# Performance work log

Hardware: AMD Instinct MI355X
Metric: run time of the kernel (lower is better)

The kernel has to match this reference:

```python
import math
import jax, jax.numpy as jnp
from jax import lax

D_MODEL = 1024
BATCH = 2
SEQ = 8192
DEPTH = 1
DEC_BATCH = 128
DEC_SEQ = 1
PAST_LEN = 2048

HEAD_DIM_A = 64
N_HEADS_A = 6
D_A = N_HEADS_A * HEAD_DIM_A
D_B = D_MODEL - D_A
N_HEADS_B = 4
HEAD_DIM_B = D_B // N_HEADS_B
DILATED_BRANCHES = ((128, 1), (512, 4), (2048, 16))
WINDOW_MAX = 2048
N_BUCKETS = 32
REL_MAX_DIST = 2048
CONV_W = 4
MLSTM_CHUNK = 128
D_FF = 4 * D_MODEL
N_GATES = 2 * N_HEADS_B
D_IN = 3 * D_A + 2 * D_B + N_GATES
SPLITS = [D_A, 2 * D_A, 3 * D_A, 3 * D_A + D_B, 3 * D_A + 2 * D_B]
EPS = 1e-6
NEG = -1e30


def rmsnorm(x, g):
    xf = x.astype(jnp.float32)
    y = xf * lax.rsqrt(jnp.mean(xf * xf, axis=-1, keepdims=True) + EPS)
    return (y * g.astype(jnp.float32)).astype(x.dtype)


def t5_bucket(dist):
    max_exact = N_BUCKETS // 2
    df = jnp.maximum(dist, 1).astype(jnp.float32)
    large = max_exact + (jnp.log(df / max_exact) / math.log(REL_MAX_DIST / max_exact)
                         * (N_BUCKETS - max_exact)).astype(jnp.int32)
    large = jnp.minimum(large, N_BUCKETS - 1)
    return jnp.where(dist < max_exact, dist, large)


def dilated_prompt(q, k, v, rel_bias, window, dil):
    B, S, H, E = q.shape
    nk = window // dil
    blk = nk
    unit = blk * dil
    s_pad = -(-S // unit) * unit
    nb = s_pad // unit
    padw = ((0, 0), (0, s_pad - S), (0, 0), (0, 0))

    def to_blocks(t):
        return jnp.pad(t, padw).reshape(B, nb, blk, dil, H, E)

    def with_prev(t):
        prev = jnp.pad(t, ((0, 0), (1, 0), (0, 0), (0, 0), (0, 0), (0, 0)))[:, :-1]
        return jnp.concatenate([prev, t], axis=2)

    qb = to_blocks(q)
    kc = with_prev(to_blocks(k))
    vc = with_prev(to_blocks(v))
    qi = jnp.arange(blk)[:, None]
    ki = jnp.arange(2 * blk)[None, :]
    j = qi + blk - ki
    band = (j >= 0) & (j <= nk)
    blk_idx = jnp.arange(nb)[:, None, None]
    mask = band[None] & (blk_idx * blk + ki[None] - blk >= 0)
    bias = rel_bias[t5_bucket(jnp.clip(j, 0, None) * dil)].astype(jnp.float32)
    bias = bias.transpose(2, 0, 1)
    scale = 1.0 / math.sqrt(E)
    s = jnp.einsum('bnqrhe,bnkrhe->bnrhqk', qb, kc).astype(jnp.float32) * scale + bias
    s = jnp.where(mask[None, :, None, None], s, NEG)
    lse = jax.nn.logsumexp(s, axis=-1)
    p = jnp.exp(s - lse[..., None]).astype(v.dtype)
    o = jnp.einsum('bnrhqk,bnkrhe->bnqrhe', p, vc).reshape(B, s_pad, H, E)[:, :S]
    lse = lse.transpose(0, 1, 4, 2, 3).reshape(B, s_pad, H)[:, :S]
    return o, lse


def dilated_step(q, k_all, v_all, rel_bias, window, dil):
    B, T, H, E = q.shape
    P = k_all.shape[1] - T
    nk = window // dil
    j = jnp.arange(nk + 1)
    idx = P + jnp.arange(T)[:, None] - j[None, :] * dil
    valid = idx >= 0
    idx = jnp.maximum(idx, 0)
    kg = k_all[:, idx]
    vg = v_all[:, idx]
    bias = rel_bias[t5_bucket(j * dil)].astype(jnp.float32).T
    scale = 1.0 / math.sqrt(E)
    s = jnp.einsum('bthe,btjhe->bthj', q, kg).astype(jnp.float32) * scale + bias
    s = jnp.where(valid[None, :, None, :], s, NEG)
    lse = jax.nn.logsumexp(s, axis=-1)
    p = jnp.exp(s - lse[..., None]).astype(v_all.dtype)
    o = jnp.einsum('bthj,btjhe->bthe', p, vg)
    return o, lse


def combine_branches(branches):
    o = jnp.stack([b[0] for b in branches])
    lse = jnp.stack([b[1] for b in branches])
    w = jax.nn.softmax(lse, axis=0).astype(o.dtype)
    return jnp.einsum('gbsh,gbshe->bshe', w, o)


def causal_conv(x, buf, w, b):
    S = x.shape[1]
    xp = jnp.concatenate([buf.astype(x.dtype), x], axis=1)
    y = b + sum(xp[:, i:i + S] * w[i] for i in range(CONV_W))
    return y, xp[:, -(CONV_W - 1):]


def mlstm_cell(q, k, v, i_pre, f_pre, C0, n0, m0):
    B, S, H, E = q.shape
    L = min(MLSTM_CHUNK, S)
    s_pad = -(-S // L) * L
    nc = s_pad // L
    pad = s_pad - S
    f32 = jnp.float32

    def chunks4(t):
        t = jnp.pad(t.astype(f32), ((0, 0), (0, pad), (0, 0), (0, 0)))
        return t.reshape(B, nc, L, H, E).transpose(1, 0, 3, 2, 4)

    def chunks3(t, fill):
        t = jnp.pad(t.astype(f32), ((0, 0), (0, pad), (0, 0)), constant_values=fill)
        return t.reshape(B, nc, L, H).transpose(1, 0, 3, 2)

    logf = jax.nn.log_sigmoid(f_pre.astype(f32))
    xs = (chunks4(q), chunks4(k), chunks4(v), chunks3(i_pre, NEG), chunks3(logf, 0.0))
    causal = jnp.tril(jnp.ones((L, L), dtype=bool))

    def step(carry, inp):
        C, n, m = carry
        qc, kc, vc, ic, fc = inp
        a = jnp.cumsum(fc, axis=-1)
        g = a + m[..., None]
        D = jnp.where(causal, a[..., :, None] - a[..., None, :] + ic[..., None, :], NEG)
        m_t = jnp.maximum(g, jnp.max(D, axis=-1))
        w_state = jnp.exp(g - m_t)
        A = jnp.einsum('bhte,bhse->bhts', qc, kc) * jnp.exp(D - m_t[..., None])
        num = (w_state[..., None] * jnp.einsum('bhvk,bhtk->bhtv', C, qc)
               + jnp.einsum('bhts,bhsv->bhtv', A, vc))
        den = w_state * jnp.einsum('bhk,bhtk->bht', n, qc) + jnp.sum(A, axis=-1)
        h = num / jnp.maximum(jnp.abs(den), jnp.exp(-m_t))[..., None]
        b_tot = a[..., -1]
        wl = b_tot[..., None] - a + ic
        m_new = jnp.maximum(b_tot + m, jnp.max(wl, axis=-1))
        wk = jnp.exp(wl - m_new[..., None])
        decay = jnp.exp(b_tot + m - m_new)
        C_new = decay[..., None, None] * C + jnp.einsum('bhs,bhsv,bhsk->bhvk', wk, vc, kc)
        n_new = decay[..., None] * n + jnp.einsum('bhs,bhsk->bhk', wk, kc)
        return (C_new, n_new, m_new), h

    (C, n, m), hs = lax.scan(step, (C0.astype(f32), n0.astype(f32), m0.astype(f32)), xs)
    h = hs.transpose(1, 0, 3, 2, 4).reshape(B, s_pad, H, E)[:, :S]
    return h, C, n, m


def hybrid_layer(x, win_k, win_v, conv_buf, C0, n0, m0, rel_bias,
                 norm1_g, w_in, gate_bias, conv_w, conv_b, wq_head, wk_head,
                 attn_out_g, mh_norm_g, skip, w_out, norm2_g, w_ff1, w_ff2):
    B, S, _ = x.shape
    h = rmsnorm(x, norm1_g)
    z = h @ w_in
    qa, ka, va, xb, ob, gates = jnp.split(z, SPLITS, axis=-1)
    qa = qa.reshape(B, S, N_HEADS_A, HEAD_DIM_A)
    ka = ka.reshape(B, S, N_HEADS_A, HEAD_DIM_A)
    va = va.reshape(B, S, N_HEADS_A, HEAD_DIM_A)

    if win_k is None:
        branches = [dilated_prompt(qa, ka, va, rel_bias, w, d) for (w, d) in DILATED_BRANCHES]
        P = min(WINDOW_MAX, S)
        new_k = ka[:, S - P:]
        new_v = va[:, S - P:]
    else:
        P = win_k.shape[1]
        k_all = jnp.concatenate([win_k.astype(ka.dtype), ka], axis=1)
        v_all = jnp.concatenate([win_v.astype(va.dtype), va], axis=1)
        branches = [dilated_step(qa, k_all, v_all, rel_bias, w, d) for (w, d) in DILATED_BRANCHES]
        new_k = k_all[:, -P:]
        new_v = v_all[:, -P:]
    out_a = rmsnorm(combine_branches(branches).reshape(B, S, D_A), attn_out_g)

    c, new_conv = causal_conv(xb, conv_buf, conv_w, conv_b)
    c_act = jax.nn.silu(c)
    c_h = c_act.reshape(B, S, N_HEADS_B, HEAD_DIM_B)
    qb = jnp.einsum('bshd,hde->bshe', c_h, wq_head)
    kb = jnp.einsum('bshd,hde->bshe', c_h, wk_head) * (1.0 / math.sqrt(HEAD_DIM_B))
    vb = xb.reshape(B, S, N_HEADS_B, HEAD_DIM_B)
    gates = gates + gate_bias
    i_pre, f_pre = gates[..., :N_HEADS_B], gates[..., N_HEADS_B:]
    hb, C, n, m = mlstm_cell(qb, kb, vb, i_pre, f_pre, C0, n0, m0)
    hb = hb * lax.rsqrt(jnp.mean(hb * hb, axis=-1, keepdims=True) + EPS)
    hb = hb.reshape(B, S, D_B) * mh_norm_g.astype(jnp.float32)
    out_b = jax.nn.sigmoid(ob) * (hb.astype(x.dtype) + skip * c_act)

    x = x + jnp.concatenate([out_a, out_b], axis=-1) @ w_out
    h2 = rmsnorm(x, norm2_g)
    x = x + jnp.square(jax.nn.relu(h2 @ w_ff1)) @ w_ff2
    return x, (new_k, new_v, new_conv, C, n, m)


def setup_inputs(seed: int = 0) -> dict:
    key = jax.random.key(seed)
    ks = jax.random.split(key, 32)
    nrm = jax.random.normal
    f32 = jnp.float32
    win_buf = min(WINDOW_MAX, PAST_LEN)
    gate_bias = jnp.concatenate([
        0.1 * nrm(ks[20], (DEPTH, N_HEADS_B), f32),
        jax.random.uniform(ks[21], (DEPTH, N_HEADS_B), f32, 3.0, 6.0)], axis=-1)
    return {
        "x_prompt": nrm(ks[0], (BATCH, SEQ, D_MODEL), f32),
        "x_sample": nrm(ks[1], (DEC_BATCH, DEC_SEQ, D_MODEL), f32),
        "cache_win_k": nrm(ks[2], (DEPTH, DEC_BATCH, win_buf, N_HEADS_A, HEAD_DIM_A), f32),
        "cache_win_v": nrm(ks[3], (DEPTH, DEC_BATCH, win_buf, N_HEADS_A, HEAD_DIM_A), f32),
        "state_conv": nrm(ks[4], (DEPTH, DEC_BATCH, CONV_W - 1, D_B), f32),
        "state_C": 0.1 * nrm(ks[5], (DEPTH, DEC_BATCH, N_HEADS_B, HEAD_DIM_B, HEAD_DIM_B), f32),
        "state_n": 0.5 * nrm(ks[6], (DEPTH, DEC_BATCH, N_HEADS_B, HEAD_DIM_B), f32),
        "state_m": nrm(ks[7], (DEPTH, DEC_BATCH, N_HEADS_B), f32),
        "rel_bias": 0.5 * nrm(ks[8], (N_BUCKETS, N_HEADS_A), f32),
        "norm1_g": 1.0 + 0.02 * nrm(ks[9], (DEPTH, D_MODEL), f32),
        "w_in": nrm(ks[10], (DEPTH, D_MODEL, D_IN), f32) * D_MODEL ** -0.5,
        "gate_bias": gate_bias,
        "conv_w": 0.5 * nrm(ks[11], (DEPTH, CONV_W, D_B), f32),
        "conv_b": 0.02 * nrm(ks[12], (DEPTH, D_B), f32),
        "wq_head": nrm(ks[13], (DEPTH, N_HEADS_B, HEAD_DIM_B, HEAD_DIM_B), f32) * HEAD_DIM_B ** -0.5,
        "wk_head": nrm(ks[14], (DEPTH, N_HEADS_B, HEAD_DIM_B, HEAD_DIM_B), f32) * HEAD_DIM_B ** -0.5,
        "attn_out_g": 1.0 + 0.02 * nrm(ks[15], (DEPTH, D_A), f32),
        "mh_norm_g": 1.0 + 0.02 * nrm(ks[16], (DEPTH, D_B), f32),
        "skip": 1.0 + 0.02 * nrm(ks[17], (DEPTH, D_B), f32),
        "w_out": nrm(ks[18], (DEPTH, D_MODEL, D_MODEL), f32) * D_MODEL ** -0.5,
        "norm2_g": 1.0 + 0.02 * nrm(ks[19], (DEPTH, D_MODEL), f32),
        "w_ff1": nrm(ks[22], (DEPTH, D_MODEL, D_FF), f32) * D_MODEL ** -0.5,
        "w_ff2": nrm(ks[23], (DEPTH, D_FF, D_MODEL), f32) * D_FF ** -0.5,
        "final_g": 1.0 + 0.02 * nrm(ks[24], (D_MODEL,), f32),
    }


def reference(x_prompt, x_sample, cache_win_k, cache_win_v, state_conv, state_C, state_n, state_m,
              rel_bias, norm1_g, w_in, gate_bias, conv_w, conv_b, wq_head, wk_head,
              attn_out_g, mh_norm_g, skip, w_out, norm2_g, w_ff1, w_ff2, final_g):
    xp, xs = x_prompt, x_sample
    Bp = x_prompt.shape[0]
    sts_p, sts_s = [], []
    for l in range(DEPTH):
        lp = (norm1_g[l], w_in[l], gate_bias[l], conv_w[l], conv_b[l], wq_head[l], wk_head[l],
              attn_out_g[l], mh_norm_g[l], skip[l], w_out[l], norm2_g[l], w_ff1[l], w_ff2[l])
        xp, st_p = hybrid_layer(
            xp, None, None,
            jnp.zeros((Bp, CONV_W - 1, D_B), xp.dtype),
            jnp.zeros((Bp, N_HEADS_B, HEAD_DIM_B, HEAD_DIM_B), jnp.float32),
            jnp.zeros((Bp, N_HEADS_B, HEAD_DIM_B), jnp.float32),
            jnp.zeros((Bp, N_HEADS_B), jnp.float32),
            rel_bias, *lp)
# ... rest of the reference not shown
```

## Files before the change

### kernel.hip

```cpp
#include <hip/hip_runtime.h>
#include <cstdio>
#include <cstdint>

constexpr int DM = 1024, SEQ = 8192, NBATCH = 2, MP = NBATCH * SEQ, NS = 128, MT = MP + NS, MPAD = 16640;
constexpr int DA = 384, DB = 640, HA = 6, HB = 4, EB = 160, DIN = 2440, ZP = 2560, DFF = 4096;
constexpr int ZQ = 0, ZK = 384, ZV = 768, ZX = 1152, ZO = 1792, ZG = 2432;
constexpr int PAST = 2048, NCH = 64, LCH = 128;
constexpr float EPS = 1e-6f;

namespace pg8 {
#define PG8_LAS __attribute__((address_space(3)))
typedef unsigned short bf16_t;
typedef short bf16x8 __attribute__((ext_vector_type(8)));
typedef float f32x4 __attribute__((ext_vector_type(4)));
typedef unsigned u32x4 __attribute__((ext_vector_type(4)));
constexpr int BM = 256, BK = 64, HALF = 128, HTB = HALF * BK * 2  , STAGE_BYTES = 8 * HTB, NXCD = 8, WGM = 8;

__host__ __device__ __forceinline__ int lds_byte(int r, int c) { const int st = (r >> 4) * 2 + (c >> 5), rr = r & 15, cc = c & 31, ob = rr * 64 + cc * 2; return st * 1024 + (ob ^ (((ob >> 9) & 1) << 5)); }
__host__ __device__ __forceinline__ void stage_rc(int b, int& R, int& C) { const int st = b / 1024, sb = b % 1024, swz = sb ^ (((sb >> 9) & 1) << 5); R = (st >> 1) * 16 + swz / 64; C = (st & 1) * 32 + (swz % 64) / 2; }
__host__ __device__ __forceinline__ int perm32(int rho) { const int n = rho >> 4, i = rho & 15; return 8 * (i >> 2) + 4 * n + (i & 3); }

struct Unit { int pm, pn; };
struct Gemm { const bf16_t* A; const bf16_t* Bt; int M, N, K; };

// ... 196 lines not shown
#pragma unroll
        for (int a = 0; a < 2; ++a)
#pragma unroll
            for (int b = 0; b < 2; ++b)
#pragma unroll
                for (int m = 0; m < 4; ++m)
#pragma unroll
                    for (int n = 0; n < 2; ++n) acc[a][b][m][n] = (f32x4){0.f, 0.f, 0.f, 0.f};
        cur = nxt; cA = nA; cB = nB; ++ui;
        if constexpr (ALIGN_EPI) { if (wr == 1) PG8_BAR; }
    }
    PG8_WAIT_V(0);
    if constexpr (!ALIGN_EPI) { if (wr == 0) PG8_BAR; }
    PG8_BAR;
    if constexpr (Epi::AFTER_DRAIN) { E.fused(acc, cur, wr, wc, fr, fq, lds, wid, lane); S.done(cur); }
#undef PG8_SA
#undef PG8_SB
#undef PG8_STAGE
#undef PG8_LDA
#undef PG8_LDB
#undef PG8_MMA
#undef PG8_WAIT_V
#undef PG8_WAIT_L
#undef PG8_BAR
#undef PG8_SCHED
}
}


#ifndef DUP_ID
#define DUP_ID 0
#endif
#ifndef DUP_N
#define DUP_N 4
#endif
#ifndef STEAL
#define STEAL 1
#endif
#define REP(id) for (int rep_ = 0; rep_ < (DUP_ID == (id) ? 1 + DUP_N : 1); ++rep_)
#ifndef MK_N_LAUNCHES
#define MK_N_LAUNCHES 1
#endif
constexpr int NWAVES = 8;
constexpr int PER_PHASE = 9;
constexpr int N_LAUNCHES = MK_N_LAUNCHES;

constexpr size_t MiB = 1u << 20;
constexpr size_t WS_CTL = 0, CTL_ZERO_BYTES = 1 * MiB;
constexpr size_t WS_WIN = 2 * MiB, WS_WOUT = 7 * MiB, WS_W1 = 9 * MiB, WS_W2 = 17 * MiB, WS_WQ = 25 * MiB, WS_WK = 25 * MiB + 256 * 1024;
constexpr size_t WS_SLAB = 526 * MiB;
constexpr size_t WS_QB = 530 * MiB, WS_KB = 551 * MiB, WS_CAB = 572 * MiB;
constexpr size_t WS_G = 26 * MiB, WS_SS1 = 27 * MiB, WS_SS2 = 29 * MiB, WS_ML = 31 * MiB, WS_BT = 31 * MiB + 4096, WS_MS = 31 * MiB + 8192;
constexpr size_t WS_LSE = 32 * MiB, WS_XN = 34 * MiB, WS_Z = 67 * MiB, WS_AO = 149 * MiB, WS_DC = 185 * MiB, WS_CS = 236 * MiB, WS_CAT = 264 * MiB;
constexpr size_t WS_X1 = 297 * MiB, WS_X1B = 362 * MiB, WS_HFF = 395 * MiB, WS_END = 593 * MiB;
static_assert(WS_XN + (size_t)MPAD * DM * 2 <= WS_Z && WS_Z + (size_t)MPAD * ZP * 2 <= WS_AO && WS_AO + (size_t)3 * MP * DA * 2 <= WS_DC, "ws map 1");
static_assert(WS_DC + (size_t)512 * 161 * 160 * 4 <= WS_CS && WS_CS + (size_t)512 * 176 * 160 * 2 <= WS_CAT && WS_CAT + (size_t)MPAD * DM * 2 <= WS_X1, "ws map 2");
static_assert(WS_X1 + (size_t)MPAD * DM * 4 <= WS_X1B && WS_X1B + (size_t)MPAD * DM * 2 <= WS_HFF && WS_HFF + (size_t)MPAD * DFF * 2 <= WS_SLAB, "ws map 3");
static_assert(WS_SS1 + (size_t)MPAD * 16 * 4 <= WS_SS2 && WS_SS2 + (size_t)MPAD * 16 * 4 <= WS_ML && WS_LSE + (size_t)3 * MP * 6 * 4 <= WS_XN && WS_G + (size_t)MPAD * 8 * 4 <= WS_SS1, "ws map 4");
constexpr int CW_TMO = 0, CW_COPYQ = 64, CW_BAR = 4096;
constexpr unsigned CP_BURST4 = 8192, CP_PER_SLICE = 24, CP_N4 = 2047 * DA / 4, CP_NQ = 2 * NS * CP_PER_SLICE;

constexpr size_t O_YP = 0, O_YS = O_YP + (size_t)MP * DM, O_PWK = O_YS + (size_t)NS * DM, O_PWV = O_PWK + (size_t)NBATCH * 2048 * DA, O_PCONV = O_PWV + (size_t)NBATCH * 2048 * DA;
constexpr size_t O_PC = O_PCONV + (size_t)NBATCH * 3 * DB, O_PN = O_PC + (size_t)NBATCH * HB * EB * EB, O_PM = O_PN + (size_t)NBATCH * HB * EB, O_SWK = O_PM + (size_t)NBATCH * HB;
constexpr size_t O_SWV = O_SWK + (size_t)NS * 2048 * DA, O_SCONV = O_SWV + (size_t)NS * 2048 * DA, O_SC = O_SCONV + (size_t)NS * 3 * DB, O_SN = O_SC + (size_t)NS * HB * EB * EB;
constexpr size_t O_SM = O_SN + (size_t)NS * HB * EB, O_END = O_SM + (size_t)NS * HB;

constexpr int RING_BYTES = 155648;
constexpr int LDSCTL_OFF = RING_BYTES, MISC_OFF = LDSCTL_OFF + 320;
constexpr int LDS_BYTES = RING_BYTES + 512;
static_assert(pg8::STAGE_BYTES <= RING_BYTES, "GEMM stage buffers fit");

// ... 283 lines not shown
    }
    for (int idx = gt; idx < NS * 2 * DB; idx += NT) { const int b = idx / (2 * DB), rr = (idx % (2 * DB)) / DB, ch = idx % DB;
        F.out[O_SCONV + (size_t)b * 3 * DB + rr * DB + ch] = F.in[I_SCONV][(size_t)b * 3 * DB + (rr + 1) * DB + ch]; }
    }
}

__device__ __forceinline__ int t5_bucket(int dist) {
    if (dist < 16) return dist;
    const int large = 16 + (int)(logf((float)dist / 16.0f) / 4.852030263919617f * 16.0f);
    return large < 31 ? large : 31;
}
__device__ __forceinline__ void build_bias_table(Frame& F, LAS float* bt) {
    for (int idx = F.tid; idx < 18 * 132; idx += 512) { const int gh = idx / 132, j = idx % 132, g = gh / 6, h = gh % 6;
        bt[idx] = j <= 128 ? F.in[I_RELB][t5_bucket(j << (2 * g)) * 6 + h] : 0.f; }
}
constexpr int VPITCH = 72;
constexpr int P2_BIAS_OFF = 0, P2_VT_OFF = 18 * 132 * 4, P2_VT_WAVE = 32 * VPITCH * 2;
__device__ __forceinline__ void attn_prompt_item(Frame& F, int item, LAS bf16* vl, const LAS float* biasT) {
    const int lane = F.lane, r32 = lane & 31, hi = lane >> 5;
    const int g = item / 3072, rem = item - g * 3072, bh = rem >> 8, tile = rem & 255, b = bh / 6, h = bh - b * 6;
    const int sh = 2 * g, nper = 256 >> sh, r = tile / nper, n = tile & (nper - 1);
    const bf16* Zb = F.Z + (size_t)b * SEQ * ZP;
    const int tq = ((32 * n + r32) << sh) + r;
    bf16x8 qf[4];
    { const bf16* qrow = Zb + (size_t)tq * ZP + ZQ + h * 64 + 8 * hi;
#pragma unroll
      for (int kk = 0; kk < 4; ++kk) qf[kk] = *(const bf16x8*)(qrow + 16 * kk); }
    f32x16 o0, o1;
#pragma unroll
    for (int i = 0; i < 16; ++i) { o0[i] = 0.f; o1[i] = 0.f; }
    float mrun = -1e30f, lrun = 0.f;
    const LAS float* bt = biasT + (g * 6 + h) * 132;
    const LAS bf16* trb = vl + (4 * hi + ((lane & 15) >> 2)) * VPITCH + 16 * ((lane >> 4) & 1) + 4 * (lane & 3);
    const int first = n < 4 ? 4 - n : 0;
    bf16x8 kf[5][4]; v4u vr[5][4];
#pragma unroll
    for (int kt = 0; kt < 5; ++kt) { if (kt >= first) { const int uk0 = 32 * n - 128 + 32 * kt;
        const bf16* krow = Zb + (size_t)(((uk0 + r32) << sh) + r) * ZP + ZK + h * 64 + 8 * hi;
#pragma unroll
        for (int kk = 0; kk < 4; ++kk) kf[kt][kk] = *(const bf16x8*)(krow + 16 * kk);
        const v4u* vrow = (const v4u*)(Zb + (size_t)(((uk0 + (lane >> 1)) << sh) + r) * ZP + ZV + h * 64 + (lane & 1) * 32);
#pragma unroll
        for (int kk = 0; kk < 4; ++kk) vr[kt][kk] = vrow[kk]; } }
#pragma unroll
    for (int kt = 0; kt < 5; ++kt) { if (kt >= first) {
        { LAS v4u* dst = (LAS v4u*)(vl + (lane >> 1) * VPITCH + (lane & 1) * 32); dst[0] = vr[kt][0]; dst[1] = vr[kt][1]; dst[2] = vr[kt][2]; dst[3] = vr[kt][3]; }
        f32x16 st;
#pragma unroll
        for (int i = 0; i < 16; ++i) st[i] = 0.f;
#pragma unroll
        for (int kk = 0; kk < 4; ++kk) st = MFMA32(kf[kt][kk], qf[kk], st);
        const int jb = r32 + 128 - 32 * kt;
        float mt = -1e30f;
#pragma unroll
        for (int i = 0; i < 16; ++i) { const int j = jb - crow(i, hi); const bool ok = (j >= 0) && (j <= 128); const int jc = j < 0 ? 0 : (j > 128 ? 128 : j);
            const float s = ok ? st[i] * 0.125f + bt[jc] : -1e30f; st[i] = s; mt = fmaxf(mt, s); }
        mt = fmaxf(mt, __shfl_xor(mt, 32));
        const float mnew = fmaxf(mrun, mt), alpha = __expf(mrun - mnew);
        float ps = 0.f;
#pragma unroll
        for (int i = 0; i < 16; ++i) { const float p = __expf(st[i] - mnew); st[i] = p; ps += p; }
        ps += __shfl_xor(ps, 32);
        lrun = lrun * alpha + ps; mrun = mnew;
#pragma unroll
        for (int i = 0; i < 16; ++i) { o0[i] *= alpha; o1[i] *= alpha; }
        v4u p0, p1;
        p0.x = pk2(st[0], st[1]); p0.y = pk2(st[2], st[3]); p0.z = pk2(st[4], st[5]); p0.w = pk2(st[6], st[7]);
        p1.x = pk2(st[8], st[9]); p1.y = pk2(st[10], st[11]); p1.z = pk2(st[12], st[13]); p1.w = pk2(st[14], st[15]);
        const bf16x8 pb0 = __builtin_bit_cast(bf16x8, p0), pb1 = __builtin_bit_cast(bf16x8, p1);
        LDS_WAIT(); CFENCE();
        { const bf16x8 a00 = cat8(tr_read(trb), tr_read(trb + 8 * VPITCH));
          const bf16x8 a01 = cat8(tr_read(trb + 16 * VPITCH), tr_read(trb + 24 * VPITCH));
          const bf16x8 a10 = cat8(tr_read(trb + 32), tr_read(trb + 8 * VPITCH + 32));
          const bf16x8 a11 = cat8(tr_read(trb + 16 * VPITCH + 32), tr_read(trb + 24 * VPITCH + 32));
          o0 = MFMA32(a00, pb0, o0); o0 = MFMA32(a01, pb1, o0);
          o1 = MFMA32(a10, pb0, o1); o1 = MFMA32(a11, pb1, o1); }
        LDS_WAIT(); CFENCE();
    } }
    const float inv = 1.0f / lrun, lse = mrun + logf(lrun);
    const size_t orow = (size_t)g * MP + (size_t)b * SEQ + tq;
    bf16* op = F.AO + orow * DA + h * 64 + 4 * hi;
#pragma unroll
    for (int k = 0; k < 4; ++k) { v2u w; w.x = pk2(o0[4 * k] * inv, o0[4 * k + 1] * inv); w.y = pk2(o0[4 * k + 2] * inv, o0[4 * k + 3] * inv); *(v2u*)(op + 8 * k) = w;
                                  v2u w2; w2.x = pk2(o1[4 * k] * inv, o1[4 * k + 1] * inv); w2.y = pk2(o1[4 * k + 2] * inv, o1[4 * k + 3] * inv); *(v2u*)(op + 32 + 8 * k) = w2; }
    if (hi == 0) F.LSE[orow * 6 + h] = lse;
}

__device__ __forceinline__ void attn_sample_item(Frame& F, int b, const LAS float* biasT, LAS float* obuf  ) {
    const int lane = F.lane, sub = lane >> 4, d4 = lane & 15, h = F.wave;
    const bf16* zrow = F.Z + (size_t)(MP + b) * ZP;
    __syncthreads();
    if (h < 6) {
        f32x4 q; { const v2u w = *(const v2u*)(zrow + ZQ + h * 64 + 4 * d4); q = (f32x4){bflo(w.x), bfhi(w.x), bflo(w.y), bfhi(w.y)}; }
        f32x4 kn, vn; { const v2u w = *(const v2u*)(zrow + ZK + h * 64 + 4 * d4); kn = (f32x4){bflo(w.x), bfhi(w.x), bflo(w.y), bfhi(w.y)};
                        const v2u w2 = *(const v2u*)(zrow + ZV + h * 64 + 4 * d4); vn = (f32x4){bflo(w2.x), bfhi(w2.x), bflo(w2.y), bfhi(w2.y)}; }
        if (sub == 0) { *(f32x4*)(F.out + O_SWK + ((size_t)b * 2048 + 2047) * DA + h * 64 + 4 * d4) = kn; *(f32x4*)(F.out + O_SWV + ((size_t)b * 2048 + 2047) * DA + h * 64 + 4 * d4) = vn; }
        const float* ck = F.in[I_CK] + (size_t)b * 2048 * DA + h * 64 + 4 * d4; const float* cv = F.in[I_CV] + (size_t)b * 2048 * DA + h * 64 + 4 * d4;
        float m = -1e30f, l = 0.f; f32x4 o = {0.f, 0.f, 0.f, 0.f};
        for (int it0 = 0; it0 < 97; it0 += 8) {
            f32x4 kb[8], vb[8];
#pragma unroll
            for (int u = 0; u < 8; ++u) { const int idx = 4 * (it0 + u) + sub; const int ic = idx < 387 ? idx : 386; const int g = ic / 129, j = ic - g * 129;
                const int row = j ? 2048 - (j << (2 * g)) : 2047; kb[u] = *(const f32x4*)(ck + (size_t)row * DA); vb[u] = *(const f32x4*)(cv + (size_t)row * DA); }
#pragma unroll
            for (int u = 0; u < 8; ++u) { const int idx = 4 * (it0 + u) + sub; const bool ok = idx < 387; const int ic = ok ? idx : 386; const int g = ic / 129, j = ic - g * 129;
                const f32x4 kk = j ? kb[u] : kn, vv = j ? vb[u] : vn;
                float s = (q[0] * kk[0] + q[1] * kk[1]) + (q[2] * kk[2] + q[3] * kk[3]);
                s += __shfl_xor(s, 1); s += __shfl_xor(s, 2); s += __shfl_xor(s, 4); s += __shfl_xor(s, 8);
                s = ok ? s * 0.125f + biasT[(g * 6 + h) * 132 + j] : -1e30f;
                const float mn = fmaxf(m, s), al = __expf(m - mn), p = ok ? __expf(s - mn) : 0.f;
                l = l * al + p; o = o * al + vv * p; m = mn; }
// ... 130 lines not shown
    mlstm_vt_ones(F, VT);
    __syncthreads();
    {
        const int ntile = F.wave < 4 ? 3 : 2;
        bf16x8 wf[3][5];
#pragma unroll
        for (int j = 0; j < 3; ++j) { const int ti = F.wave + 8 * (j < ntile ? j : 0); const bf16* wb_ = (ti >= 10 ? F.WK : F.WQ) + (size_t)h * 25600 + (size_t)((ti % 10) * 16 + fr) * 160 + 8 * fq;
#pragma unroll
            for (int kk = 0; kk < 5; ++kk) wf[j][kk] = *(const bf16x8*)(wb_ + 32 * kk); }
#pragma unroll
        for (int j = 0; j < 3; ++j) { if (j < ntile) { const int ti = F.wave + 8 * j; const bool isk = ti >= 10; const int e0 = (ti % 10) * 16 + 4 * fq;
            for (int tt = 0; tt < 8; ++tt) { const int t = 16 * tt + fr;
                f32x4 acc = {0.f, 0.f, 0.f, 0.f};
#pragma unroll
                for (int kk = 0; kk < 5; ++kk) acc = MFMA16(wf[j][kk], *(const LAS bf16x8*)(CA + t * CAP + 32 * kk + 8 * fq), acc);
                v2u w; w.x = pk2(acc[0], acc[1]); w.y = pk2(acc[2], acc[3]);
                if (!isk) *(v2u*)(F.QB + (row0 + t) * DB + h * 160 + e0) = w;
                else { *(v2u*)(F.KB + (row0 + t) * DB + h * 160 + e0) = w; const float wk = GA[t];
                       v2u ws; ws.x = pk2(acc[0] * wk, acc[1] * wk); ws.y = pk2(acc[2] * wk, acc[3] * wk); *(LAS v2u*)(KS + t * CAP + e0) = ws; } } } }
    }
    __syncthreads();
    for (int tix = F.wave; tix < 110; tix += 8) { const int vt = tix / 10, et = tix - vt * 10;
        f32x4 acc = {0.f, 0.f, 0.f, 0.f};
        const LAS bf16* ap = VT + (8 * fq + (fr >> 2)) * VTP + vt * 16 + 4 * (fr & 3);
        const LAS bf16* bp = KS + (8 * fq + (fr >> 2)) * CAP + et * 16 + 4 * (fr & 3);
#pragma unroll
        for (int ks = 0; ks < 4; ++ks) { const bf16x8 a = cat8(tr_read(ap + 32 * ks * VTP), tr_read(ap + (32 * ks + 4) * VTP));
                                         const bf16x8 bq = cat8(tr_read(bp + 32 * ks * CAP), tr_read(bp + (32 * ks + 4) * CAP)); acc = MFMA16(a, bq, acc); }
        float* dp = F.DC + ((size_t)item * 161 + vt * 16 + 4 * fq) * 160 + et * 16 + fr;
#pragma unroll
        for (int r = 0; r < 4; ++r) if (vt * 16 + 4 * fq + r <= 160) dp[r * 160] = acc[r];
    }
}
__device__ __forceinline__ void mlstm_scan(Frame& F) {
    LAS float* SA = (LAS float*)F.lds; LAS float* SB = SA + 512; LAS float* SM = SA + 1024;
    __syncthreads();
    for (int idx = F.tid; idx < 512; idx += 512) { SA[idx] = F.BT[idx]; SB[idx] = F.ML[idx]; }
    __syncthreads();
    if (F.tid < 8) { const int chain = F.tid; float m = 0.f;
        for (int c = 0; c < 64; ++c) { const float bt = SA[chain * 64 + c], ml = SB[chain * 64 + c], mn = fmaxf(bt + m, ml);
            SM[chain * 64 + c] = m; SA[chain * 64 + c] = expf(bt + m - mn); SB[chain * 64 + c] = expf(ml - mn); m = mn; }
        SM[512 + chain] = m; }
    __syncthreads();
    if (F.vcu == 0) { F.MS[F.tid] = SM[F.tid]; if (F.tid < 8) F.out[O_PM + F.tid] = SM[512 + F.tid]; }
    const int gt = F.vcu * 512 + F.tid, NT = F.G * 512;
    for (int ec = gt; ec < 8 * 25760; ec += NT) { const int chain = ec / 25760, el = ec - chain * 25760;
        float C = 0.f;
        const float* dc = F.DC + (size_t)chain * 64 * 25760 + el; bf16* cs = F.CS + (size_t)chain * 64 * 28160 + el;
        for (int c0 = 0; c0 < 64; c0 += 16) { float d[16];
#pragma unroll
            for (int j = 0; j < 16; ++j) d[j] = __builtin_nontemporal_load(dc + (size_t)(c0 + j) * 25760);
#pragma unroll
            for (int j = 0; j < 16; ++j) { cs[(size_t)(c0 + j) * 28160] = (bf16)(pk2(C, 0.f) & 0xffffu); C = SA[chain * 64 + c0 + j] * C + SB[chain * 64 + c0 + j] * d[j]; } }
        if (el < 25600) F.out[O_PC + (size_t)chain * 25600 + el] = C; else F.out[O_PN + (size_t)chain * 160 + (el - 25600)] = C;
    }
    __syncthreads();
}
__device__ __forceinline__ void mlstm_stageC_item(Frame& F, int item, bool flip) {
    int lane = F.lane; asm volatile("" : "+v"(lane));
    const int bh = item >> 6, c = item & 63, b = bh >> 2, h = bh & 3, fr = lane & 15, fq = lane >> 4, tid = lane + 64 * F.wave;
    const size_t row0 = (size_t)b * SEQ + (size_t)c * 128;
    LAS bf16* VT = (LAS bf16*)(F.lds + MC_VT);
    LAS float* GU = (LAS float*)(F.lds + MC_GA); LAS float* GM = GU + 128; LAS float* GW = GU + 256; LAS float* GE = GU + 384;
    __syncthreads();
    if (F.wave == 0) {
        const float gb_i = F.in[I_GB][h], gb_f = F.in[I_GB][4 + h], mprev = F.MS[item];
        const float* g0 = F.Gt + (row0 + 2 * lane) * 8;
        const float gi0 = g0[h] + gb_i, gf0 = g0[4 + h] + gb_f, gi1 = g0[8 + h] + gb_i, gf1 = g0[12 + h] + gb_f;
        const float lf0 = log_sigmoid(gf0), lf1 = log_sigmoid(gf1), pair = lf0 + lf1;
        float incl = pair;
#pragma unroll
        for (int o = 1; o < 64; o <<= 1) { const float t = __shfl_up(incl, o); if (lane >= o) incl += t; }
        const float a0 = (incl - pair) + lf0, a1 = incl;
        const float u0 = gi0 - a0, u1 = gi1 - a1;
        float pm = fmaxf(u0, u1);
#pragma unroll
        for (int o = 1; o < 64; o <<= 1) { const float t = __shfl_up(pm, o); if (lane >= o) pm = fmaxf(pm, t); }
        float pe = __shfl_up(pm, 1); if (lane == 0) pe = -1e30f;
// ... 44 lines not shown
        float pa[4], pb[4];
#pragma unroll
        for (int r = 0; r < 4; ++r) { const int s0 = 32 * i + 4 * fq + r, s1 = s0 + 16;
            pa[r] = s0 <= tq ? sa[r] * __expf(ua[r] - Mt) : 0.f; pb[r] = s1 <= tq ? sb[r] * __expf(ub[r] - Mt) : 0.f; }
        v4u pw; pw.x = pk2(pa[0], pa[1]); pw.y = pk2(pa[2], pa[3]); pw.z = pk2(pb[0], pb[1]); pw.w = pk2(pb[2], pb[3]);
        const bf16x8 pf = __builtin_bit_cast(bf16x8, pw);
        const LAS bf16* vp = VT + (32 * i + 4 * fq + (fr >> 2)) * VTP + 4 * (fr & 3);
#pragma unroll
        for (int vt = 0; vt < 11; ++vt) { const bf16x8 a = cat8(tr_read(vp + vt * 16), tr_read(vp + 16 * VTP + vt * 16)); acc[vt] = MFMA16(a, pf, acc[vt]); }
        if (more) {
#pragma unroll
            for (int kk = 0; kk < 5; ++kk) { ka[kk] = na[kk]; kb[kk] = nb[kk]; } }
    }
    const float den = __shfl(acc[10][0], fr);
    const float inv = 1.0f / fmaxf(fabsf(den), en);
    float ss = 0.f;
#pragma unroll
    for (int vt = 0; vt < 10; ++vt) { acc[vt] = acc[vt] * inv; ss += (acc[vt][0] * acc[vt][0] + acc[vt][1] * acc[vt][1]) + (acc[vt][2] * acc[vt][2] + acc[vt][3] * acc[vt][3]); }
    ss += __shfl_xor(ss, 16); ss += __shfl_xor(ss, 32);
    const float rs = 1.0f / sqrtf(ss * (1.0f / 160.0f) + EPS);
#pragma unroll
    for (int vt = 0; vt < 10; ++vt) { const int ch = h * 160 + vt * 16 + 4 * fq;
        const v2u caw = *(const v2u*)(F.CAB + row * DB + ch);
        const v2u obw = *(const v2u*)(F.Z + row * ZP + ZO + ch);
        const f32x4 ca = {bflo(caw.x), bfhi(caw.x), bflo(caw.y), bfhi(caw.y)};
        const f32x4 ob = {bflo(obw.x), bfhi(obw.x), bflo(obw.y), bfhi(obw.y)};
        const f32x4 mg = *(const f32x4*)(F.in[I_MHG] + ch), sk = *(const f32x4*)(F.in[I_SKIP] + ch);
        float o[4];
#pragma unroll
        for (int e = 0; e < 4; ++e) o[e] = sigmoidf(ob[e]) * (acc[vt][e] * rs * mg[e] + sk[e] * ca[e]);
        v2u w; w.x = pk2(o[0], o[1]); w.y = pk2(o[2], o[3]);
        *(v2u*)(F.CAT + row * DM + DA + ch) = w; }
}
__device__ __forceinline__ void attn_combine_row(Frame& F, int row) {
    const int lane = F.lane;
    float o[6]; float ss = 0.f;
#pragma unroll
    for (int h = 0; h < 6; ++h) {
        const float l0 = F.LSE[(size_t)row * 6 + h], l1 = F.LSE[((size_t)MP + row) * 6 + h], l2 = F.LSE[((size_t)2 * MP + row) * 6 + h];
        const float mx = fmaxf(l0, fmaxf(l1, l2)), e0 = __expf(l0 - mx), e1 = __expf(l1 - mx), e2 = __expf(l2 - mx), inv = 1.0f / (e0 + e1 + e2);
        const float a0 = bf2f(F.AO[(size_t)row * DA + h * 64 + lane]), a1 = bf2f(F.AO[((size_t)MP + row) * DA + h * 64 + lane]), a2 = bf2f(F.AO[((size_t)2 * MP + row) * DA + h * 64 + lane]);
        o[h] = (e0 * a0 + e1 * a1 + e2 * a2) * inv; ss += o[h] * o[h]; }
    ss = wave_sum(ss);
    const float rstd = 1.0f / sqrtf(ss * (1.0f / 384.0f) + EPS);
#pragma unroll
    for (int h = 0; h < 6; ++h) F.CAT[(size_t)row * DM + h * 64 + lane] = (bf16)(pk2(o[h] * rstd * F.in[I_AOG][h * 64 + lane], 0.f) & 0xffffu);
}
__device__ __forceinline__ void final_norm_row(Frame& F, int m) {
    float* row = m < MP ? F.out + O_YP + (size_t)m * DM : F.out + O_YS + (size_t)(m - MP) * DM;
    f32x4* xr = (f32x4*)row + F.lane; const f32x4* gr = (const f32x4*)F.in[I_FG] + F.lane;
    f32x4 v[4]; float s = 0.f;
    if (m < MP) {
#pragma unroll
        for (int j = 0; j < 4; ++j) v[j] = xr[64 * j];
    } else {
        const f32x4* x1 = (const f32x4*)(F.X1 + (size_t)m * DM) + F.lane;
#pragma unroll
        for (int j = 0; j < 4; ++j) v[j] = x1[64 * j];
#pragma unroll
        for (int ks = 0; ks < 8; ++ks) { const f32x4* sl = (const f32x4*)(F.SLAB + ((size_t)ks * NS + (m - MP)) * DM) + F.lane;
#pragma unroll
            for (int j = 0; j < 4; ++j) v[j] = v[j] + sl[64 * j]; }
    }
#pragma unroll
    for (int j = 0; j < 4; ++j) s += (v[j].x * v[j].x + v[j].y * v[j].y) + (v[j].z * v[j].z + v[j].w * v[j].w);
    const float rstd = 1.0f / sqrtf(wave_sum(s) * (1.f / DM) + EPS);
#pragma unroll
    for (int j = 0; j < 4; ++j) xr[64 * j] = v[j] * rstd * gr[64 * j];
}

struct Args { const float* in[24]; float* out; unsigned char* ws; int ph_lo, ph_hi, li, pad; };
__global__ void __launch_bounds__(NWAVES * 64, 2) mega_fwd(Args args) {
    extern __shared__ __attribute__((aligned(16))) unsigned char lds[];
    Frame F;
    F.lds = (LAS unsigned char*)lds;
    F.MISC = (volatile LAS unsigned*)(F.lds + MISC_OFF);
    F.tid = threadIdx.x; F.lane = F.tid & 63; F.wave = __builtin_amdgcn_readfirstlane(F.tid >> 6);
    F.G = gridDim.x; { const int bx = blockIdx.x; F.vcu = (F.G % 8 == 0) ? (bx % 8) * (F.G / 8) + bx / 8 : bx; }
    unsigned char* ws = args.ws; F.ws = ws; F.out = args.out;
#pragma unroll
    for (int i = 0; i < 24; ++i) F.in[i] = args.in[i];
    F.ctl = (gu32*)(ws + WS_CTL);
    F.WIN = (bf16*)(ws + WS_WIN); F.WOUT = (bf16*)(ws + WS_WOUT); F.W1 = (bf16*)(ws + WS_W1); F.W2 = (bf16*)(ws + WS_W2); F.WQ = (bf16*)(ws + WS_WQ); F.WK = (bf16*)(ws + WS_WK);
    F.XN = (bf16*)(ws + WS_XN); F.Z = (bf16*)(ws + WS_Z); F.AO = (bf16*)(ws + WS_AO); F.CS = (bf16*)(ws + WS_CS); F.CAT = (bf16*)(ws + WS_CAT); F.X1B = (bf16*)(ws + WS_X1B); F.HFF = (bf16*)(ws + WS_HFF); F.QB = (bf16*)(ws + WS_QB); F.KB = (bf16*)(ws + WS_KB); F.CAB = (bf16*)(ws + WS_CAB);
    F.Gt = (float*)(ws + WS_G); F.SS1 = (float*)(ws + WS_SS1); F.SS2 = (float*)(ws + WS_SS2); F.ML = (float*)(ws + WS_ML); F.BT = (float*)(ws + WS_BT); F.MS = (float*)(ws + WS_MS);
    F.LSE = (float*)(ws + WS_LSE); F.DC = (float*)(ws + WS_DC); F.X1 = (float*)(ws + WS_X1); F.SLAB = (float*)(ws + WS_SLAB);
    for (int u = F.tid; u < (LDS_BYTES - LDSCTL_OFF) / 4; u += NWAVES * 64) ((LAS unsigned*)(F.lds + LDSCTL_OFF))[u] = 0u;
    __syncthreads();
    XcdBarrier bar; bar.bar = (unsigned*)(F.ctl + CW_BAR); bar.x = 0; bar.st = nullptr;
    if (N_LAUNCHES != PER_PHASE) bar = xcd_barrier_post((unsigned*)(F.ctl + CW_BAR), F.MISC + 8);
#define GRID_BAR() do { if (N_LAUNCHES != PER_PHASE) { if (STEAL) xcd_barrier_steal(bar, F); else xcd_barrier(bar); } } while (0)
    const int lo = args.ph_lo, hi = args.ph_hi;
#define IN(k) (lo <= (k) && (k) < hi)
#define BOTH(k) (IN(k) && IN((k) + 1))
    const int gw = F.vcu * NWAVES + F.wave, NGW = F.G * NWAVES;

    if (IN(0)) { p0_prologue(F); if (BOTH(0)) GRID_BAR(); }

    if (IN(1)) {
        const int xl = (int)blockIdx.x & 7, slot = (int)blockIdx.x >> 3;
        constexpr int P1_SLOTS = 27;
        if (slot < P1_SLOTS) {
            pg8::Gemm g{F.XN, F.WIN, MP, ZP, DM}; pg8::StaticOrder S; S.init(MP, ZP, 8 * P1_SLOTS, slot * 8 + xl);
            pg8::EpiZ E{F.Z, F.Gt};
            REP(3) pg8::gemm_phase<pg8::EpiZ, pg8::StaticOrder, true, true>(F.lds, g, S, E);
        } else {
            const int cw = (slot - P1_SLOTS) * 8 + xl;
            SEpiZ SE{F.Z, F.Gt};
            for (int u = cw; u < 80; u += 8 * (32 - P1_SLOTS)) small_gemm<2, SEpiZ>(F, F.XN + (size_t)MP * DM, F.WIN, DM, 0, DM, 32 * u, SE);
        }
        if (BOTH(1)) GRID_BAR();
    }

    if (IN(2)) {
        __syncthreads();
        LAS float* biasT = (LAS float*)(F.lds + P2_BIAS_OFF);
        build_bias_table(F, biasT);
        __syncthreads();
        { const int gt = F.vcu * 512 + F.tid, NT = F.G * 512;
          for (int idx = gt; idx < NBATCH * 2048 * (2 * DA / 8); idx += NT) { const int cg = idx % 96, rr = idx / 96, b = rr / 2048, t = rr % 2048;
              const v4u w = *(const v4u*)(F.Z + ((size_t)b * SEQ + (SEQ - 2048) + t) * ZP + ZK + cg * 8);
              const int col = cg * 8; float* dst = col < DA ? F.out + O_PWK + ((size_t)b * 2048 + t) * DA + col : F.out + O_PWV + ((size_t)b * 2048 + t) * DA + (col - DA);
              *(f32x4*)dst = (f32x4){bflo(w.x), bfhi(w.x), bflo(w.y), bfhi(w.y)}; *(f32x4*)(dst + 4) = (f32x4){bflo(w.z), bfhi(w.z), bflo(w.w), bfhi(w.w)}; }
          for (int idx = gt; idx < NBATCH * 3 * DB; idx += NT) { const int b = idx / (3 * DB), rr = (idx % (3 * DB)) / DB, ch = idx % DB;
              F.out[O_PCONV + idx] = bf2f(F.Z[((size_t)b * SEQ + (SEQ - 3) + rr) * ZP + ZX + ch]); } }
        { LAS float* obuf = (LAS float*)(F.lds + P2_VT_OFF);
          REP(4) for (int b = F.vcu; b < NS; b += F.G) attn_sample_item(F, b, biasT, obuf); }
        __syncthreads();
        { LAS bf16* vl = (LAS bf16*)(F.lds + P2_VT_OFF + F.wave * P2_VT_WAVE);
          const bool light = F.vcu < NS; const int nit = light ? 3 : 6, base = light ? gw * 3 : 3072 + (gw - NS * NWAVES) * 6;
          REP(5) for (int j = 0; j < nit; ++j) attn_prompt_item(F, base + j, vl, biasT); }
        __syncthreads();
        { LAS float* sb = (LAS float*)(F.lds);
          REP(6) for (int it = F.vcu; it < NS * HB; it += F.G) mlstm_sample_item(F, it, sb); }
        __syncthreads();
        REP(7) for (int it = F.vcu; it < 512; it += F.G) mlstm_stageA_item(F, it);
        if (BOTH(2)) GRID_BAR();
    }

    if (IN(3)) { if (F.vcu < 16) { SEpiX1 SE{F.in[I_XS], F.X1, F.X1B, F.SS1}; small_gemm<4, SEpiX1>(F, F.CAT + (size_t)MP * DM, F.WOUT, DM, 0, DM, 64 * F.vcu, SE); }
        REP(8) mlstm_scan(F); if (BOTH(3)) GRID_BAR(); }

    if (IN(4)) {
        REP(9) { bool flip = false; for (int it = F.vcu; it < 512; it += F.G) { mlstm_stageC_item(F, it, flip); flip = !flip; } }
        REP(10) for (int m = gw; m < MP; m += NGW) attn_combine_row(F, m);
        if (F.vcu < 128) { SEpiFF1 SE{F.HFF, F.SS1}; small_gemm<2, SEpiFF1>(F, F.X1B + (size_t)MP * DM, F.W1, DM, 0, DM, 32 * F.vcu, SE); }
        if (BOTH(4)) GRID_BAR();
    }

    if (IN(5)) {
        __syncthreads();
        pg8::Gemm g{F.CAT, F.WOUT, MP, DM, DM}; pg8::StaticOrder S; S.init(MP, DM, F.G, (int)blockIdx.x);
        pg8::EpiX1 E{F.in[I_XP], F.in[I_XS], F.X1, F.X1B, F.SS1};
        REP(11) pg8::gemm_phase<pg8::EpiX1, pg8::StaticOrder, true, true>(F.lds, g, S, E);
        { const int u = F.vcu & 31, ks = F.vcu >> 5; if (ks < 8) { SEpiSlab SE{F.SLAB + (size_t)ks * NS * DM}; small_gemm<2, SEpiSlab>(F, F.HFF + (size_t)MP * DFF, F.W2, DFF, 512 * ks, 512 * ks + 512, 32 * u, SE); } }
        if (BOTH(5)) GRID_BAR();
    }
    if (IN(6)) {
        const int xl = (int)blockIdx.x & 7, slot = (int)blockIdx.x >> 3;
        constexpr int P6_SLOTS = 26;
        if (slot < P6_SLOTS) {
            pg8::Gemm g{F.X1B, F.W1, MP, DFF, DM}; pg8::StaticOrder S; S.init(MP, DFF, 8 * P6_SLOTS, slot * 8 + xl);
            pg8::EpiFF1 E{F.HFF, F.SS1};
            pg8::gemm_phase<pg8::EpiFF1, pg8::StaticOrder, true, true>(F.lds, g, S, E);
        }
        if (BOTH(6)) GRID_BAR();
    }
    if (IN(7)) {
        pg8::Gemm g{F.HFF, F.W2, MP, DM, DFF}; pg8::StaticOrder S; S.init(MP, DM, F.G, (int)blockIdx.x);
        pg8::EpiX2 E{F.X1, F.out + O_YP, F.out + O_YS, F.SS2};
        REP(13) pg8::gemm_phase<pg8::EpiX2, pg8::StaticOrder, true, true>(F.lds, g, S, E);
        if (BOTH(7)) GRID_BAR();
    }
    if (IN(8)) { REP(14) for (int m = gw; m < MT; m += NGW) final_norm_row(F, m); REP(15) copy_drain(F); }
#undef IN
#undef BOTH
}

extern "C" void kernel_launch(void* const* d_in, const int* in_sizes, int n_in, void* d_out, int out_size, void* d_ws, size_t ws_size, hipStream_t stream) {
    static int grid = 0;
    if (grid == 0) {
        if (n_in != 24 || (size_t)out_size != O_END || ws_size < WS_END) { fprintf(stderr, "kernel_launch: unexpected sizes n_in %d out %d ws %zu\n", n_in, out_size, ws_size); grid = -1; return; }
        int dev = 0, cus = 0, per_cu = 0;
        if (hipGetDevice(&dev) != hipSuccess || hipDeviceGetAttribute(&cus, hipDeviceAttributeMultiprocessorCount, dev) != hipSuccess) { grid = -1; return; }
        if (hipFuncSetAttribute((const void*)mega_fwd, hipFuncAttributeMaxDynamicSharedMemorySize, LDS_BYTES) != hipSuccess) { fprintf(stderr, "kernel_launch: hipFuncSetAttribute failed\n"); grid = -1; return; }
        if (hipOccupancyMaxActiveBlocksPerMultiprocessor(&per_cu, (const void*)mega_fwd, NWAVES * 64, LDS_BYTES) != hipSuccess || per_cu < 1) { fprintf(stderr, "kernel_launch: occupancy query says %d blocks per CU\n", per_cu); (void)hipGetLastError(); grid = -1; return; }
        grid = cus;
    }
    if (grid < 0) return;
    (void)hipMemsetAsync((char*)d_ws + WS_CTL, 0, CTL_ZERO_BYTES, stream);
    Args a{};
    for (int i = 0; i < 24; ++i) a.in[i] = (const float*)d_in[i];
    a.out = (float*)d_out; a.ws = (unsigned char*)d_ws;
    if (N_LAUNCHES == PER_PHASE) {
        for (int li = 0; li < PER_PHASE; ++li) { a.ph_lo = li; a.ph_hi = li + 1; a.li = li; hipLaunchKernelGGL(mega_fwd, dim3(grid), dim3(NWAVES * 64), LDS_BYTES, stream, a); }
    } else {
        a.ph_lo = 0; a.ph_hi = PER_PHASE; a.li = 0;
        hipLaunchKernelGGL(mega_fwd, dim3(grid), dim3(NWAVES * 64), LDS_BYTES, stream, a);
    }
}
```

Measured before the change: 969.1 us.

## Prefetch K/V tiles, split scan and combine off GEMM workgroups, batch combine rows

The prompt attention item now keeps only one K/V tile in registers plus a prefetch of the next, instead of loading all five tiles up front. This lowers register pressure while still overlapping global loads with compute. Phase 3 runs the mLSTM scan only on workgroups not busy with the sample out-projection GEMM. Phase 4 moves the attention-branch combine to workgroups not doing the FF1 small GEMM and processes two rows per wave to raise load parallelism. A PH duplication macro for timing and a smaller DUP_N debug count are also added.

```diff
diff --git a/kernel.hip b/kernel.hip
--- a/kernel.hip
+++ b/kernel.hip
@@ -252,11 +252,13 @@
 #define DUP_ID 0
 #endif
 #ifndef DUP_N
-#define DUP_N 4
+#define DUP_N 2
 #endif
 #ifndef STEAL
 #define STEAL 1
 #endif
+__device__ __forceinline__ bool launder_lane(int& a, int& b) { asm volatile("" : "+v"(a), "+v"(b)); return true; }
+#define PH(k) for (int ph_ = 0; ph_ < (DUP_ID == 100 + (k) ? 1 + DUP_N : 1) && launder_lane(F_tid_ref, F_lane_ref); ++ph_)
 #define REP(id) for (int rep_ = 0; rep_ < (DUP_ID == (id) ? 1 + DUP_N : 1); ++rep_)
 #ifndef MK_N_LAUNCHES
 #define MK_N_LAUNCHES 1
@@ -606,24 +608,24 @@
     float mrun = -1e30f, lrun = 0.f;
     const LAS float* bt = biasT + (g * 6 + h) * 132;
     const LAS bf16* trb = vl + (4 * hi + ((lane & 15) >> 2)) * VPITCH + 16 * ((lane >> 4) & 1) + 4 * (lane & 3);
-    const int first = n < 4 ? 4 - n : 0;
-    bf16x8 kf[5][4]; v4u vr[5][4];
-#pragma unroll
-    for (int kt = 0; kt < 5; ++kt) { if (kt >= first) { const int uk0 = 32 * n - 128 + 32 * kt;
-        const bf16* krow = Zb + (size_t)(((uk0 + r32) << sh) + r) * ZP + ZK + h * 64 + 8 * hi;
-#pragma unroll
-        for (int kk = 0; kk < 4; ++kk) kf[kt][kk] = *(const bf16x8*)(krow + 16 * kk);
-        const v4u* vrow = (const v4u*)(Zb + (size_t)(((uk0 + (lane >> 1)) << sh) + r) * ZP + ZV + h * 64 + (lane & 1) * 32);
-#pragma unroll
-        for (int kk = 0; kk < 4; ++kk) vr[kt][kk] = vrow[kk]; } }
-#pragma unroll
-    for (int kt = 0; kt < 5; ++kt) { if (kt >= first) {
-        { LAS v4u* dst = (LAS v4u*)(vl + (lane >> 1) * VPITCH + (lane & 1) * 32); dst[0] = vr[kt][0]; dst[1] = vr[kt][1]; dst[2] = vr[kt][2]; dst[3] = vr[kt][3]; }
+    int kt = n < 4 ? 4 - n : 0;
+    bf16x8 kf[4]; v4u vr[4];
+#define AP_LOAD(kf_, vr_, kt_) do { const int uk0_ = 32 * n - 128 + 32 * (kt_); \
+        const bf16* krow_ = Zb + (size_t)(((uk0_ + r32) << sh) + r) * ZP + ZK + h * 64 + 8 * hi; \
+        _Pragma("unroll") for (int kk = 0; kk < 4; ++kk) kf_[kk] = *(const bf16x8*)(krow_ + 16 * kk); \
+        const v4u* vrow_ = (const v4u*)(Zb + (size_t)(((uk0_ + (lane >> 1)) << sh) + r) * ZP + ZV + h * 64 + (lane & 1) * 32); \
+        _Pragma("unroll") for (int kk = 0; kk < 4; ++kk) vr_[kk] = vrow_[kk]; } while (0)
+    AP_LOAD(kf, vr, kt);
+    for (; kt < 5; ++kt) {
+        bf16x8 kn[4]; v4u vn[4];
+        const bool more = kt < 4;
+        if (more) AP_LOAD(kn, vn, kt + 1);
+        { LAS v4u* dst = (LAS v4u*)(vl + (lane >> 1) * VPITCH + (lane & 1) * 32); dst[0] = vr[0]; dst[1] = vr[1]; dst[2] = vr[2]; dst[3] = vr[3]; }
         f32x16 st;
 #pragma unroll
         for (int i = 0; i < 16; ++i) st[i] = 0.f;
 #pragma unroll
-        for (int kk = 0; kk < 4; ++kk) st = MFMA32(kf[kt][kk], qf[kk], st);
+        for (int kk = 0; kk < 4; ++kk) st = MFMA32(kf[kk], qf[kk], st);
         const int jb = r32 + 128 - 32 * kt;
         float mt = -1e30f;
 #pragma unroll
@@ -650,7 +652,11 @@
           o0 = MFMA32(a00, pb0, o0); o0 = MFMA32(a01, pb1, o0);
           o1 = MFMA32(a10, pb0, o1); o1 = MFMA32(a11, pb1, o1); }
         LDS_WAIT(); CFENCE();
-    } }
+        if (more) {
+#pragma unroll
+            for (int kk = 0; kk < 4; ++kk) { kf[kk] = kn[kk]; vr[kk] = vn[kk]; } }
+    }
+#undef AP_LOAD
     const float inv = 1.0f / lrun, lse = mrun + logf(lrun);
     const size_t orow = (size_t)g * MP + (size_t)b * SEQ + tq;
     bf16* op = F.AO + orow * DA + h * 64 + 4 * hi;
@@ -847,7 +853,7 @@
         for (int r = 0; r < 4; ++r) if (vt * 16 + 4 * fq + r <= 160) dp[r * 160] = acc[r];
     }
 }
-__device__ __forceinline__ void mlstm_scan(Frame& F) {
+__device__ __forceinline__ void mlstm_scan(Frame& F, int rank, int nwg) {
     LAS float* SA = (LAS float*)F.lds; LAS float* SB = SA + 512; LAS float* SM = SA + 1024;
     __syncthreads();
     for (int idx = F.tid; idx < 512; idx += 512) { SA[idx] = F.BT[idx]; SB[idx] = F.ML[idx]; }
@@ -857,8 +863,8 @@
             SM[chain * 64 + c] = m; SA[chain * 64 + c] = expf(bt + m - mn); SB[chain * 64 + c] = expf(ml - mn); m = mn; }
         SM[512 + chain] = m; }
     __syncthreads();
-    if (F.vcu == 0) { F.MS[F.tid] = SM[F.tid]; if (F.tid < 8) F.out[O_PM + F.tid] = SM[512 + F.tid]; }
-    const int gt = F.vcu * 512 + F.tid, NT = F.G * 512;
+    if (rank == 0) { F.MS[F.tid] = SM[F.tid]; if (F.tid < 8) F.out[O_PM + F.tid] = SM[512 + F.tid]; }
+    const int gt = rank * 512 + F.tid, NT = nwg * 512;
     for (int ec = gt; ec < 8 * 25760; ec += NT) { const int chain = ec / 25760, el = ec - chain * 25760;
         float C = 0.f;
         const float* dc = F.DC + (size_t)chain * 64 * 25760 + el; bf16* cs = F.CS + (size_t)chain * 64 * 28160 + el;
@@ -969,19 +975,26 @@
         v2u w; w.x = pk2(o[0], o[1]); w.y = pk2(o[2], o[3]);
         *(v2u*)(F.CAT + row * DM + DA + ch) = w; }
 }
-__device__ __forceinline__ void attn_combine_row(Frame& F, int row) {
+__device__ __forceinline__ void attn_combine_rows2(Frame& F, int rowa, int rowb) {
     const int lane = F.lane;
-    float o[6]; float ss = 0.f;
-#pragma unroll
-    for (int h = 0; h < 6; ++h) {
-        const float l0 = F.LSE[(size_t)row * 6 + h], l1 = F.LSE[((size_t)MP + row) * 6 + h], l2 = F.LSE[((size_t)2 * MP + row) * 6 + h];
-        const float mx = fmaxf(l0, fmaxf(l1, l2)), e0 = __expf(l0 - mx), e1 = __expf(l1 - mx), e2 = __expf(l2 - mx), inv = 1.0f / (e0 + e1 + e2);
-        const float a0 = bf2f(F.AO[(size_t)row * DA + h * 64 + lane]), a1 = bf2f(F.AO[((size_t)MP + row) * DA + h * 64 + lane]), a2 = bf2f(F.AO[((size_t)2 * MP + row) * DA + h * 64 + lane]);
-        o[h] = (e0 * a0 + e1 * a1 + e2 * a2) * inv; ss += o[h] * o[h]; }
-    ss = wave_sum(ss);
-    const float rstd = 1.0f / sqrtf(ss * (1.0f / 384.0f) + EPS);
-#pragma unroll
-    for (int h = 0; h < 6; ++h) F.CAT[(size_t)row * DM + h * 64 + lane] = (bf16)(pk2(o[h] * rstd * F.in[I_AOG][h * 64 + lane], 0.f) & 0xffffu);
+    float la[2][18], av[2][18];
+#pragma unroll
+    for (int q = 0; q < 2; ++q) { const int row = q ? rowb : rowa;
+#pragma unroll
+        for (int g = 0; g < 3; ++g)
+#pragma unroll
+            for (int h = 0; h < 6; ++h) { la[q][g * 6 + h] = F.LSE[((size_t)g * MP + row) * 6 + h]; av[q][g * 6 + h] = bf2f(F.AO[((size_t)g * MP + row) * DA + h * 64 + lane]); } }
+#pragma unroll
+    for (int q = 0; q < 2; ++q) { const int row = q ? rowb : rowa;
+        float o[6]; float ss = 0.f;
+#pragma unroll
+        for (int h = 0; h < 6; ++h) { const float l0 = la[q][h], l1 = la[q][6 + h], l2 = la[q][12 + h];
+            const float mx = fmaxf(l0, fmaxf(l1, l2)), e0 = __expf(l0 - mx), e1 = __expf(l1 - mx), e2 = __expf(l2 - mx), inv = 1.0f / (e0 + e1 + e2);
+            o[h] = (e0 * av[q][h] + e1 * av[q][6 + h] + e2 * av[q][12 + h]) * inv; ss += o[h] * o[h]; }
+        ss = wave_sum(ss);
+        const float rstd = 1.0f / sqrtf(ss * (1.0f / 384.0f) + EPS);
+#pragma unroll
+        for (int h = 0; h < 6; ++h) F.CAT[(size_t)row * DM + h * 64 + lane] = (bf16)(pk2(o[h] * rstd * F.in[I_AOG][h * 64 + lane], 0.f) & 0xffffu); }
 }
 __device__ __forceinline__ void final_norm_row(Frame& F, int m) {
     float* row = m < MP ? F.out + O_YP + (size_t)m * DM : F.out + O_YS + (size_t)(m - MP) * DM;
@@ -1027,14 +1040,15 @@
     XcdBarrier bar; bar.bar = (unsigned*)(F.ctl + CW_BAR); bar.x = 0; bar.st = nullptr;
     if (N_LAUNCHES != PER_PHASE) bar = xcd_barrier_post((unsigned*)(F.ctl + CW_BAR), F.MISC + 8);
 #define GRID_BAR() do { if (N_LAUNCHES != PER_PHASE) { if (STEAL) xcd_barrier_steal(bar, F); else xcd_barrier(bar); } } while (0)
+    int& F_tid_ref = F.tid; int& F_lane_ref = F.lane;
     const int lo = args.ph_lo, hi = args.ph_hi;
 #define IN(k) (lo <= (k) && (k) < hi)
 #define BOTH(k) (IN(k) && IN((k) + 1))
     const int gw = F.vcu * NWAVES + F.wave, NGW = F.G * NWAVES;
 
-    if (IN(0)) { p0_prologue(F); if (BOTH(0)) GRID_BAR(); }
-
-    if (IN(1)) {
+    if (IN(0)) PH(0) { p0_prologue(F); if (BOTH(0)) GRID_BAR(); }
+
+    if (IN(1)) PH(1) {
         const int xl = (int)blockIdx.x & 7, slot = (int)blockIdx.x >> 3;
         constexpr int P1_SLOTS = 27;
         if (slot < P1_SLOTS) {
@@ -1049,7 +1063,7 @@
         if (BOTH(1)) GRID_BAR();
     }
 
-    if (IN(2)) {
+    if (IN(2)) PH(2) {
         __syncthreads();
         LAS float* biasT = (LAS float*)(F.lds + P2_BIAS_OFF);
         build_bias_table(F, biasT);
@@ -1075,17 +1089,18 @@
         if (BOTH(2)) GRID_BAR();
     }
 
-    if (IN(3)) { if (F.vcu < 16) { SEpiX1 SE{F.in[I_XS], F.X1, F.X1B, F.SS1}; small_gemm<4, SEpiX1>(F, F.CAT + (size_t)MP * DM, F.WOUT, DM, 0, DM, 64 * F.vcu, SE); }
-        REP(8) mlstm_scan(F); if (BOTH(3)) GRID_BAR(); }
-
-    if (IN(4)) {
+    if (IN(3)) PH(3) { if (F.vcu < 16) { SEpiX1 SE{F.in[I_XS], F.X1, F.X1B, F.SS1}; small_gemm<4, SEpiX1>(F, F.CAT + (size_t)MP * DM, F.WOUT, DM, 0, DM, 64 * F.vcu, SE); }
+        else { REP(8) mlstm_scan(F, F.vcu - 16, F.G - 16); }
+        if (BOTH(3)) GRID_BAR(); }
+
+    if (IN(4)) PH(4) {
         REP(9) { bool flip = false; for (int it = F.vcu; it < 512; it += F.G) { mlstm_stageC_item(F, it, flip); flip = !flip; } }
-        REP(10) for (int m = gw; m < MP; m += NGW) attn_combine_row(F, m);
         if (F.vcu < 128) { SEpiFF1 SE{F.HFF, F.SS1}; small_gemm<2, SEpiFF1>(F, F.X1B + (size_t)MP * DM, F.W1, DM, 0, DM, 32 * F.vcu, SE); }
+        else { const int w2 = gw - 128 * NWAVES; REP(10) for (int m = 2 * w2; m < MP; m += 2 * 128 * NWAVES) attn_combine_rows2(F, m, m + 1); }
         if (BOTH(4)) GRID_BAR();
     }
 
-    if (IN(5)) {
+    if (IN(5)) PH(5) {
         __syncthreads();
         pg8::Gemm g{F.CAT, F.WOUT, MP, DM, DM}; pg8::StaticOrder S; S.init(MP, DM, F.G, (int)blockIdx.x);
         pg8::EpiX1 E{F.in[I_XP], F.in[I_XS], F.X1, F.X1B, F.SS1};
@@ -1093,7 +1108,7 @@
         { const int u = F.vcu & 31, ks = F.vcu >> 5; if (ks < 8) { SEpiSlab SE{F.SLAB + (size_t)ks * NS * DM}; small_gemm<2, SEpiSlab>(F, F.HFF + (size_t)MP * DFF, F.W2, DFF, 512 * ks, 512 * ks + 512, 32 * u, SE); } }
         if (BOTH(5)) GRID_BAR();
     }
-    if (IN(6)) {
+    if (IN(6)) PH(6) {
         const int xl = (int)blockIdx.x & 7, slot = (int)blockIdx.x >> 3;
         constexpr int P6_SLOTS = 26;
         if (slot < P6_SLOTS) {
@@ -1103,7 +1118,7 @@
         }
         if (BOTH(6)) GRID_BAR();
     }
-    if (IN(7)) {
+    if (IN(7)) PH(7) {
         pg8::Gemm g{F.HFF, F.W2, MP, DM, DFF}; pg8::StaticOrder S; S.init(MP, DM, F.G, (int)blockIdx.x);
         pg8::EpiX2 E{F.X1, F.out + O_YP, F.out + O_YS, F.SS2};
         REP(13) pg8::gemm_phase<pg8::EpiX2, pg8::StaticOrder, true, true>(F.lds, g, S, E);
```

New measurement: 954.0 us. No clear change (-1.6%).
